# Kernel tuning notes

Hardware: AMD Instinct MI355X
Metric: run time of the kernel (lower is better)

## Reference

```python
"""Hybrid decoder layer with Hymba-style parallel head groups: a causal multi-scale pooling mixer and a Griffin RG-LRU recurrent mixer.

Input  x: (BATCH, SEQ, D_MODEL) float32.
Output  : (BATCH, SEQ, D_MODEL), the final-RMSNorm'd residual stream after DEPTH layers.
Each layer runs: RMSNorm -> one combined input projection whose columns are split into
[pool group | RG-LRU x-branch | RG-LRU gate branch] -> the two mixers in parallel ->
per-group output RMSNorm -> concatenation -> one output projection -> residual add ->
RMSNorm -> SwiGLU FFN -> residual add.
"""
import jax, jax.numpy as jnp
from jax import lax

D_MODEL = 1024
BATCH = 4
SEQ = 4096
DEPTH = 1

POOL_WIDTH = D_MODEL // 2
POOL_WINDOWS = (2, 4, 8, 16)
POOL_GROUP = POOL_WIDTH // len(POOL_WINDOWS)
LRU_WIDTH = D_MODEL - POOL_WIDTH
LRU_HEADS = 8
LRU_HEAD_DIM = LRU_WIDTH // LRU_HEADS
CONV_WIDTH = 4
LRU_C = 8.0
MIX_WIDTH = POOL_WIDTH + LRU_WIDTH
IN_WIDTH = POOL_WIDTH + 2 * LRU_WIDTH
D_FF = ((8 * D_MODEL // 3 + 255) // 256) * 256
EPS = 1e-6


def rmsnorm(x, g):
    xf = x.astype(jnp.float32)
    y = xf * lax.rsqrt(jnp.mean(xf * xf, axis=-1, keepdims=True) + EPS)
    return (y * g.astype(jnp.float32)).astype(x.dtype)


def pool_mixer(u, pool_w, pool_scale):
    """Causal multi-scale pooling: u (B,S,POOL_WIDTH) -> (B,S,POOL_WIDTH)."""
    B, S, _ = u.shape
    uf = u.astype(jnp.float32)
    pos = jnp.arange(1, S + 1, dtype=jnp.float32)[None, :, None]
    outs = []
    for g, w in enumerate(POOL_WINDOWS):
        ug = uf[..., g * POOL_GROUP:(g + 1) * POOL_GROUP]
        cs = jnp.cumsum(ug, axis=1)
        lag = jnp.pad(cs[:, :S - w], ((0, 0), (w, 0), (0, 0)))
        mean = (cs - lag) / jnp.minimum(pos, float(w))
        outs.append(mean - ug)
    d = jnp.stack(outs, axis=2)
    y = jnp.einsum('bsgc,gcd->bsgd', d, pool_w.astype(jnp.float32)).reshape(B, S, POOL_WIDTH)
    return (y * pool_scale.astype(jnp.float32)).astype(u.dtype)


def causal_depthwise_conv(u, w, b):
    """u (B,S,C), w (CONV_WIDTH,C): y_t = sum_k w_k u_{t-CONV_WIDTH+1+k} + b."""
    C = u.shape[-1]
    y = lax.conv_general_dilated(
        u, w[:, None, :].astype(u.dtype), window_strides=(1,),
        padding=[(CONV_WIDTH - 1, 0)], dimension_numbers=('NWC', 'WIO', 'NWC'),
        feature_group_count=C)
    return y + b.astype(u.dtype)


def _lin_combine(c1, c2):
    a1, b1 = c1
    a2, b2 = c2
    return a1 * a2, a2 * b1 + b2


def rg_lru(xc, w_a, b_a, w_i, b_i, lam):
    """Real-gated linear recurrent unit over positions. xc (B,S,LRU_WIDTH)."""
    B, S, C = xc.shape
    xf = xc.astype(jnp.float32)
    xh = xf.reshape(B, S, LRU_HEADS, LRU_HEAD_DIM)
    r = jax.nn.sigmoid(jnp.einsum('bshc,hcd->bshd', xh, w_a.astype(jnp.float32)).reshape(B, S, C) + b_a.astype(jnp.float32))
    i = jax.nn.sigmoid(jnp.einsum('bshc,hcd->bshd', xh, w_i.astype(jnp.float32)).reshape(B, S, C) + b_i.astype(jnp.float32))
    log_a = -LRU_C * r * jax.nn.softplus(-lam.astype(jnp.float32))
    a = jnp.exp(log_a)
    mult = jnp.sqrt(jnp.maximum(-jnp.expm1(2.0 * log_a), 0.0))
    bterm = mult * (i * xf)
    _, h = lax.associative_scan(_lin_combine, (a, bterm), axis=1)
    return h.astype(xc.dtype)


def setup_inputs(seed: int = 0) -> dict:
    key = jax.random.key(seed)
    ks = jax.random.split(key, 24)
    f32 = jnp.float32

    def nrm(k, shape, fan_in):
        return jax.random.normal(k, shape, f32) * (fan_in ** -0.5)

    def gain(k, shape):
        return 1.0 + 0.05 * jax.random.normal(k, shape, f32)

    x = jax.random.normal(ks[0], (BATCH, SEQ, D_MODEL), f32)
    ln1_g = gain(ks[1], (DEPTH, D_MODEL))
    w_in = nrm(ks[2], (DEPTH, D_MODEL, IN_WIDTH), D_MODEL)
    pool_w = nrm(ks[3], (DEPTH, len(POOL_WINDOWS), POOL_GROUP, POOL_GROUP), POOL_GROUP)
    pool_scale = 1.0 + 0.1 * jax.random.normal(ks[4], (DEPTH, POOL_WIDTH), f32)
    conv_w = nrm(ks[5], (DEPTH, CONV_WIDTH, LRU_WIDTH), CONV_WIDTH)
    conv_b = 0.02 * jax.random.normal(ks[6], (DEPTH, LRU_WIDTH), f32)
    w_a = nrm(ks[7], (DEPTH, LRU_HEADS, LRU_HEAD_DIM, LRU_HEAD_DIM), LRU_HEAD_DIM)
    b_a = 0.02 * jax.random.normal(ks[8], (DEPTH, LRU_WIDTH), f32)
    w_i = nrm(ks[9], (DEPTH, LRU_HEADS, LRU_HEAD_DIM, LRU_HEAD_DIM), LRU_HEAD_DIM)
    b_i = 0.02 * jax.random.normal(ks[10], (DEPTH, LRU_WIDTH), f32)
    u = jax.random.uniform(ks[11], (DEPTH, LRU_WIDTH), f32, minval=0.9, maxval=0.999)
    s = u ** (1.0 / LRU_C)
    lam = jnp.log(s) - jnp.log1p(-s)
    gn_pool_g = gain(ks[12], (DEPTH, POOL_WIDTH))
    gn_lru_g = gain(ks[13], (DEPTH, LRU_WIDTH))
    w_out = nrm(ks[14], (DEPTH, MIX_WIDTH, D_MODEL), MIX_WIDTH)
    ln2_g = gain(ks[15], (DEPTH, D_MODEL))
    w_ffn_gate = nrm(ks[16], (DEPTH, D_MODEL, D_FF), D_MODEL)
    w_ffn_up = nrm(ks[17], (DEPTH, D_MODEL, D_FF), D_MODEL)
    w_ffn_down = nrm(ks[18], (DEPTH, D_FF, D_MODEL), D_FF)
    lnf_g = gain(ks[19], (D_MODEL,))
    return {"x": x, "ln1_g": ln1_g, "w_in": w_in, "pool_w": pool_w, "pool_scale": pool_scale,
            "conv_w": conv_w, "conv_b": conv_b, "w_a": w_a, "b_a": b_a, "w_i": w_i, "b_i": b_i,
            "lam": lam, "gn_pool_g": gn_pool_g, "gn_lru_g": gn_lru_g, "w_out": w_out,
            "ln2_g": ln2_g, "w_ffn_gate": w_ffn_gate, "w_ffn_up": w_ffn_up,
            "w_ffn_down": w_ffn_down, "lnf_g": lnf_g}


def reference(x, ln1_g, w_in, pool_w, pool_scale, conv_w, conv_b, w_a, b_a, w_i, b_i,
              lam, gn_pool_g, gn_lru_g, w_out, ln2_g, w_ffn_gate, w_ffn_up, w_ffn_down, lnf_g):
    h = x
    for l in range(DEPTH):
        n = rmsnorm(h, ln1_g[l])
        proj = n @ w_in[l]
        u_pool = proj[..., :POOL_WIDTH]
        u_lru = proj[..., POOL_WIDTH:POOL_WIDTH + LRU_WIDTH]
        u_gate = proj[..., POOL_WIDTH + LRU_WIDTH:]
        y_pool = pool_mixer(u_pool, pool_w[l], pool_scale[l])
        xc = causal_depthwise_conv(u_lru, conv_w[l], conv_b[l])
        y_lru = rg_lru(xc, w_a[l], b_a[l], w_i[l], b_i[l], lam[l]) * jax.nn.gelu(u_gate)
        mix = jnp.concatenate([rmsnorm(y_pool, gn_pool_g[l]), rmsnorm(y_lru, gn_lru_g[l])], axis=-1)
        h = h + mix @ w_out[l]
        n2 = rmsnorm(h, ln2_g[l])
        h = h + (jax.nn.silu(n2 @ w_ffn_gate[l]) * (n2 @ w_ffn_up[l])) @ w_ffn_down[l]
    return rmsnorm(h, lnf_g)
```

## Files before the change

kernel.hip:

```cpp
#include <hip/hip_runtime.h>
#include <hip/hip_cooperative_groups.h>
#include <cstdio>
#include <cstdint>
namespace cg = cooperative_groups;
namespace pg8 {
#define PG8_LAS __attribute__((address_space(3)))
typedef unsigned short bf16_t;
typedef short bf16x8 __attribute__((ext_vector_type(8)));
typedef float f32x4 __attribute__((ext_vector_type(4)));
typedef unsigned u32x4 __attribute__((ext_vector_type(4)));
constexpr int BM = 256, BK = 64, HALF = 128, HTB = HALF * BK * 2  , STAGE_BYTES = 8 * HTB, NXCD = 8, WGM = 8;

__host__ __device__ __forceinline__ int lds_byte(int r, int c) { const int st = (r >> 4) * 2 + (c >> 5), rr = r & 15, cc = c & 31, ob = rr * 64 + cc * 2; return st * 1024 + (ob ^ (((ob >> 9) & 1) << 5)); }
__host__ __device__ __forceinline__ void stage_rc(int b, int& R, int& C) { const int st = b / 1024, sb = b % 1024, swz = sb ^ (((sb >> 9) & 1) << 5); R = (st >> 1) * 16 + swz / 64; C = (st & 1) * 32 + (swz % 64) / 2; }
__host__ __device__ __forceinline__ int perm32(int rho) { const int n = rho >> 4, i = rho & 15; return 8 * (i >> 2) + 4 * n + (i & 3); }

struct Unit { int pm, pn; };
struct Gemm { const bf16_t* A; const bf16_t* Bt; int M, N, K; };

struct StaticOrder {
    int nM, nN, nwg, G, c;
    __host__ __device__ void init(int M, int N, int G_, int c_) { nM = M / BM; nN = N / BM; nwg = nM * nN; G = G_; c = c_; }
    __host__ __device__ bool next(int i, Unit& u) const {
        const long L = (long)i * G + c; if (L >= nwg) return false;
        int wgid = (int)L; { const int q = nwg / NXCD, r = nwg % NXCD, xcd = wgid % NXCD, off = wgid / NXCD; wgid = (xcd < r ? xcd * (q + 1) : r * (q + 1) + (xcd - r) * q) + off; }
        const int nig = WGM * nN, gid = wgid / nig, fm = gid * WGM, gsz = (nM - fm) < WGM ? (nM - fm) : WGM;
        u.pm = fm + ((wgid % nig) % gsz); u.pn = (wgid % nig) / gsz; return true;
    }
    __device__ __forceinline__ void a_ready(const Unit&) const {}
    __device__ __forceinline__ void done(const Unit&) const {}
};

__device__ __forceinline__ unsigned cvt_pk_bf16(float lo, float hi) { unsigned r; asm volatile("v_cvt_pk_bf16_f32 %0, %1, %2" : "=v"(r) : "v"(lo), "v"(hi)); return r; }
typedef unsigned u32x2 __attribute__((ext_vector_type(2)));
struct EpiStoreBf16 {
    static constexpr bool PERM = true, AFTER_DRAIN = false;
    bf16_t* O; int ldc;
    __device__ __forceinline__ void operator()(const f32x4 (&acc)[2][2][4][2], const Unit& u, int wr, int wc, int fr, int fq) const {
        const int row0 = u.pm * BM + wr * 64 + fr, col0 = u.pn * BM + wc * 32 + 8 * fq;
#pragma unroll
        for (int ai = 0; ai < 2; ++ai)
#pragma unroll
            for (int m = 0; m < 4; ++m) { bf16_t* rowp = O + (size_t)(row0 + ai * HALF + m * 16) * ldc + col0;
#pragma unroll
                for (int bj = 0; bj < 2; ++bj) { const f32x4 v0 = acc[ai][bj][m][0], v1 = acc[ai][bj][m][1];
                    u32x4 w; w.x = cvt_pk_bf16(v0[0], v0[1]); w.y = cvt_pk_bf16(v0[2], v0[3]); w.z = cvt_pk_bf16(v1[0], v1[1]); w.w = cvt_pk_bf16(v1[2], v1[3]);
                    *(u32x4*)(rowp + bj * HALF) = w; } }
    }
};
struct EpiSwiGLU {
    static constexpr bool PERM = true, AFTER_DRAIN = false;
    bf16_t* O; int ldo; const float* sumsq; float inv_n, eps;
    __device__ __forceinline__ void operator()(const f32x4 (&acc)[2][2][4][2], const Unit& u, int wr, int wc, int fr, int fq) const {
        const int row0 = u.pm * BM + wr * 64 + fr, col0 = u.pn * HALF + wc * 32 + 8 * fq;
#pragma unroll
        for (int ai = 0; ai < 2; ++ai)
#pragma unroll
            for (int m = 0; m < 4; ++m) { const int row = row0 + ai * HALF + m * 16;
                const float rs = __builtin_amdgcn_rsqf(sumsq[row] * inv_n + eps);
                float o[8];
#pragma unroll
                for (int n = 0; n < 2; ++n)
#pragma unroll
                    for (int j = 0; j < 4; ++j) { const float g = acc[ai][0][m][n][j] * rs, up = acc[ai][1][m][n][j] * rs;
                        o[n * 4 + j] = g * __builtin_amdgcn_rcpf(1.0f + __expf(-g)) * up; }
                u32x4 w; w.x = cvt_pk_bf16(o[0], o[1]); w.y = cvt_pk_bf16(o[2], o[3]); w.z = cvt_pk_bf16(o[4], o[5]); w.w = cvt_pk_bf16(o[6], o[7]);
                *(u32x4*)(O + (size_t)row * ldo + col0) = w; }
    }
};
template <bool WITH_HB> struct EpiResid {
    static constexpr bool PERM = false, AFTER_DRAIN = false;
    const float* base; float* out; bf16_t* hb; const float* g; float* sumsq; int ldc;
    __device__ __forceinline__ void operator()(const f32x4 (&acc)[2][2][4][2], const Unit& u, int wr, int wc, int fr, int fq) const {
        const int col0 = u.pn * BM + wc * 32 + 4 * fq;
        f32x4 gv[2][2];
        if (WITH_HB) {
#pragma unroll
            for (int bj = 0; bj < 2; ++bj)
#pragma unroll
                for (int n = 0; n < 2; ++n) gv[bj][n] = *(const f32x4*)(g + col0 + bj * HALF + n * 16);
        }
#pragma unroll
        for (int ai = 0; ai < 2; ++ai)
#pragma unroll
            for (int m = 0; m < 4; ++m) { const int r = u.pm * BM + ai * HALF + wr * 64 + m * 16 + fr; const size_t off = (size_t)r * ldc + col0; float ss = 0.f;
#pragma unroll
                for (int bj = 0; bj < 2; ++bj)
#pragma unroll
                    for (int n = 0; n < 2; ++n) { const f32x4 bs = *(const f32x4*)(base + off + bj * HALF + n * 16); const f32x4 h = bs + acc[ai][bj][m][n];
                        *(f32x4*)(out + off + bj * HALF + n * 16) = h; ss += (h[0] * h[0] + h[1] * h[1]) + (h[2] * h[2] + h[3] * h[3]);
                        if (WITH_HB) { const f32x4 hg = h * gv[bj][n]; u32x2 w; w.x = cvt_pk_bf16(hg[0], hg[1]); w.y = cvt_pk_bf16(hg[2], hg[3]); *(u32x2*)(hb + off + bj * HALF + n * 16) = w; } }
                ss += __shfl_xor(ss, 16); ss += __shfl_xor(ss, 32);
                if (fq == 0) atomicAdd(sumsq + r, ss);
                if (m & 1) asm volatile("" ::: "memory"); }
    }
};
template <class Epi, class Sched, bool ALIGN_EPI = false, bool SP2 = false>
__device__ __forceinline__ void gemm_phase(PG8_LAS unsigned char* lds, const Gemm g, const Sched& S, const Epi& E) {
    const int tid = threadIdx.x, wid = __builtin_amdgcn_readfirstlane(tid >> 6), lane = tid & 63, wr = wid >> 2, wc = wid & 3, fr = lane & 15, fq = lane >> 4;
    const int K = g.K, nt = K / BK;
    unsigned voffA[2], voffB[2];
#pragma unroll
    for (int i = 0; i < 2; ++i) { int R, C; stage_rc(tid * 16 + i * 8192, R, C); const int Rb = Epi::PERM ? ((R & ~31) + perm32(R & 31)) : R;
        voffA[i] = (unsigned)(R * K + C) * 2u; voffB[i] = (unsigned)(Rb * K + C) * 2u; }
    const size_t kstep = (size_t)(BK * 2);
    const size_t hstep = (size_t)HALF * K * 2;
    const size_t tstep = 2 * hstep;
    const unsigned ldsw = (unsigned)wid * 1024u;
    const int aoff = lds_byte(wr * 64 + fr, fq * 8), boff = lds_byte(wc * 32 + fr, fq * 8);
#define PG8_SA(b, h) (((b) * 2 + (h)) * HTB)
#define PG8_SB(b, h) ((4 + (b) * 2 + (h)) * HTB)
#define PG8_STAGE(bufoff, gbase, voff) do { _Pragma("unroll") for (int _i = 0; _i < 2; ++_i) \
        __builtin_amdgcn_global_load_lds((const unsigned*)((const char*)(gbase) + (voff)[_i]), (PG8_LAS unsigned*)(lds + (bufoff) + ldsw + _i * 8192), 16, 0, 0); } while (0)
#define PG8_LDA(dst, b, h) do { _Pragma("unroll") for (int m = 0; m < 4; ++m) _Pragma("unroll") for (int k = 0; k < 2; ++k) dst[m][k] = *(const PG8_LAS bf16x8*)(lds + PG8_SA(b, h) + aoff + m * 2048 + k * 1024); } while (0)
#define PG8_LDB(dst, b, h) do { _Pragma("unroll") for (int n = 0; n < 2; ++n) _Pragma("unroll") for (int k = 0; k < 2; ++k) dst[n][k] = *(const PG8_LAS bf16x8*)(lds + PG8_SB(b, h) + boff + n * 2048 + k * 1024); } while (0)
#define PG8_MMA(ai, bj, At, Bt) do { __builtin_amdgcn_s_setprio(1); _Pragma("unroll") for (int m = 0; m < 4; ++m) _Pragma("unroll") for (int n = 0; n < 2; ++n) _Pragma("unroll") for (int k = 0; k < 2; ++k) \
        acc[ai][bj][m][n] = __builtin_amdgcn_mfma_f32_16x16x32_bf16(Bt[n][k], At[m][k], acc[ai][bj][m][n], 0, 0, 0); __builtin_amdgcn_s_setprio(0); } while (0)
#define PG8_WAIT_V(n) asm volatile("s_waitcnt vmcnt(" #n ")" ::: "memory")
#define PG8_WAIT_L(n) asm volatile("s_waitcnt lgkmcnt(" #n ")" ::: "memory")
#define PG8_BAR __builtin_amdgcn_s_barrier()
#define PG8_SCHED __builtin_amdgcn_sched_barrier(0)
    Unit cur, nxt; int ui = 0;
    if (!S.next(0, cur)) return;
    f32x4 acc[2][2][4][2];
#pragma unroll
    for (int a = 0; a < 2; ++a)
#pragma unroll
        for (int b = 0; b < 2; ++b)
#pragma unroll
            for (int m = 0; m < 4; ++m)
#pragma unroll
                for (int n = 0; n < 2; ++n) acc[a][b][m][n] = (f32x4){0.f, 0.f, 0.f, 0.f};
    bf16x8 At[4][2], B0[2][2], B1[2][2];
    const char* cA = (const char*)g.A + (size_t)cur.pm * tstep; const char* cB = (const char*)g.Bt + (size_t)cur.pn * tstep;
    S.a_ready(cur);
    if constexpr (SP2) {
        PG8_STAGE(PG8_SB(0, 0), cB, voffB); PG8_STAGE(PG8_SB(0, 1), cB + hstep, voffB); PG8_STAGE(PG8_SA(0, 0), cA, voffA); PG8_STAGE(PG8_SA(0, 1), cA + hstep, voffA);
        if (wr == 1) PG8_BAR;
        PG8_WAIT_V(2); PG8_BAR;
        PG8_STAGE(PG8_SB(1, 0), cB + kstep, voffB); PG8_STAGE(PG8_SA(1, 0), cA + kstep, voffA); PG8_STAGE(PG8_SB(1, 1), cB + hstep + kstep, voffB);
        PG8_WAIT_V(6); PG8_BAR;
    } else {
        PG8_STAGE(PG8_SB(0, 0), cB, voffB); PG8_STAGE(PG8_SA(0, 0), cA, voffA); PG8_STAGE(PG8_SB(0, 1), cB + hstep, voffB); PG8_STAGE(PG8_SA(0, 1), cA + hstep, voffA);
        if (wr == 1) PG8_BAR;
        PG8_WAIT_V(4); PG8_BAR;
        PG8_STAGE(PG8_SB(1, 0), cB + kstep, voffB); PG8_STAGE(PG8_SA(1, 0), cA + kstep, voffA); PG8_STAGE(PG8_SB(1, 1), cB + hstep + kstep, voffB);
        PG8_WAIT_V(6); PG8_BAR;
    }
    for (;;) {
        const bool has_next = S.next(ui + 1, nxt);
        const char* nA = has_next ? (const char*)g.A + (size_t)nxt.pm * tstep : cA; const char* nB = has_next ? (const char*)g.Bt + (size_t)nxt.pn * tstep : cB;
        for (int t = 0; t < nt; t += 2) {
            const bool last = (t == nt - 2);
            const char* a1 = cA + (size_t)(t + 1) * kstep;
            const char* a2 = last ? nA : cA + (size_t)(t + 2) * kstep; const char* b2 = last ? nB : cB + (size_t)(t + 2) * kstep;
            const char* a3 = a2 + kstep; const char* b3 = b2 + kstep;
            if (last && has_next) S.a_ready(nxt);
            if constexpr (SP2) {
            PG8_LDB(B0, 0, 0); PG8_LDB(B1, 0, 1); PG8_SCHED; PG8_LDA(At, 0, 0); PG8_STAGE(PG8_SA(1, 1), a1 + hstep, voffA);
            PG8_WAIT_V(8); PG8_WAIT_L(0); PG8_BAR; PG8_MMA(0, 0, At, B0); PG8_MMA(0, 1, At, B1); PG8_BAR; PG8_SCHED;
            PG8_LDA(At, 0, 1); PG8_STAGE(PG8_SB(0, 0), b2, voffB); PG8_STAGE(PG8_SB(0, 1), b2 + hstep, voffB); PG8_STAGE(PG8_SA(0, 0), a2, voffA);
            PG8_WAIT_V(8); PG8_WAIT_L(0); PG8_BAR; PG8_MMA(1, 0, At, B0); PG8_MMA(1, 1, At, B1); PG8_BAR; PG8_SCHED;
            PG8_LDB(B0, 1, 0); PG8_LDB(B1, 1, 1); PG8_SCHED; PG8_LDA(At, 1, 0); PG8_STAGE(PG8_SA(0, 1), a2 + hstep, voffA);
            PG8_WAIT_V(8); PG8_WAIT_L(0); PG8_BAR; PG8_MMA(0, 0, At, B0); PG8_MMA(0, 1, At, B1); PG8_BAR; PG8_SCHED;
            PG8_LDA(At, 1, 1); PG8_STAGE(PG8_SB(1, 0), b3, voffB); PG8_STAGE(PG8_SB(1, 1), b3 + hstep, voffB); PG8_STAGE(PG8_SA(1, 0), a3, voffA);
            PG8_WAIT_V(8); PG8_WAIT_L(0); PG8_BAR; PG8_MMA(1, 0, At, B0); PG8_MMA(1, 1, At, B1); PG8_BAR; PG8_SCHED;
            } else {
            PG8_LDB(B0, 0, 0); PG8_SCHED; PG8_LDA(At, 0, 0); PG8_STAGE(PG8_SA(1, 1), a1 + hstep, voffA);
            PG8_WAIT_L(8); PG8_BAR; PG8_WAIT_L(0); PG8_MMA(0, 0, At, B0); PG8_BAR; PG8_SCHED;
            PG8_LDB(B1, 0, 1); PG8_STAGE(PG8_SB(0, 0), b2, voffB);
            PG8_BAR; PG8_WAIT_L(0); PG8_MMA(0, 1, At, B1); PG8_BAR;
            PG8_LDA(At, 0, 1); PG8_STAGE(PG8_SA(0, 0), a2, voffA);
            PG8_BAR; PG8_WAIT_L(0); PG8_MMA(1, 0, At, B0); PG8_BAR; PG8_SCHED;
            PG8_STAGE(PG8_SB(0, 1), b2 + hstep, voffB);
            PG8_WAIT_V(6); PG8_BAR; PG8_MMA(1, 1, At, B1); PG8_BAR;
            PG8_LDB(B0, 1, 0); PG8_SCHED; PG8_LDA(At, 1, 0); PG8_STAGE(PG8_SA(0, 1), a2 + hstep, voffA);
            PG8_WAIT_L(8); PG8_BAR; PG8_WAIT_L(0); PG8_MMA(0, 0, At, B0); PG8_BAR; PG8_SCHED;
            PG8_LDB(B1, 1, 1); PG8_STAGE(PG8_SB(1, 0), b3, voffB);
            PG8_BAR; PG8_WAIT_L(0); PG8_MMA(0, 1, At, B1); PG8_BAR;
            PG8_LDA(At, 1, 1); PG8_STAGE(PG8_SA(1, 0), a3, voffA);
            PG8_BAR; PG8_WAIT_L(0); PG8_MMA(1, 0, At, B0); PG8_BAR; PG8_SCHED;
            PG8_STAGE(PG8_SB(1, 1), b3 + hstep, voffB);
            PG8_WAIT_V(6); PG8_BAR; PG8_MMA(1, 1, At, B1); PG8_BAR;
            }
        }
        if constexpr (ALIGN_EPI) { if (wr == 0) PG8_BAR; }
        if constexpr (!Epi::AFTER_DRAIN) { E(acc, cur, wr, wc, fr, fq); S.done(cur); }
        if (!has_next) break;
#pragma unroll
        for (int a = 0; a < 2; ++a)
#pragma unroll
            for (int b = 0; b < 2; ++b)
#pragma unroll
                for (int m = 0; m < 4; ++m)
#pragma unroll
                    for (int n = 0; n < 2; ++n) acc[a][b][m][n] = (f32x4){0.f, 0.f, 0.f, 0.f};
        cur = nxt; cA = nA; cB = nB; ++ui;
        if constexpr (ALIGN_EPI) { if (wr == 1) PG8_BAR; }
    }
    PG8_WAIT_V(0);
    if constexpr (!ALIGN_EPI) { if (wr == 0) PG8_BAR; }
    PG8_BAR;
    if constexpr (Epi::AFTER_DRAIN) { E.fused(acc, cur, wr, wc, fr, fq, lds, wid, lane); S.done(cur); }
#undef PG8_SA
#undef PG8_SB
#undef PG8_STAGE
#undef PG8_LDA
#undef PG8_LDB
#undef PG8_MMA
#undef PG8_WAIT_V
#undef PG8_WAIT_L
#undef PG8_BAR
#undef PG8_SCHED
}
}

constexpr int NB = 4, SEQ = 4096, D = 1024, M = NB * SEQ, NIN = 1536, PW = 512, LW = 512, DFF = 2816, NGU = 2 * DFF;
constexpr float EPS = 1e-6f;
constexpr int MT = 2, CH = 16 * MT, NCHUNK = SEQ / CH, NT2 = NB * NCHUNK;
constexpr int NWAVES = 8;
constexpr int LDS_BYTES = 147456;

constexpr size_t KiB = 1024, MiB = 1u << 20;
constexpr size_t WS_SS2 = 0, WS_SS3 = 64 * KiB, WS_NSP = 128 * KiB;
constexpr size_t WS_BAR = 192 * KiB, BAR_BYTES = 16 * KiB;
constexpr size_t WS_POOLWT = 256 * KiB, WS_WAT = 384 * KiB, WS_WIT = 448 * KiB;
constexpr size_t WS_AGGA = 1 * MiB, WS_AGGB = 1 * MiB + 512 * KiB;
constexpr size_t WS_WIN = 2 * MiB, WS_WOUT = 5 * MiB, WS_WGU = 7 * MiB, WS_WD = 18 * MiB;
constexpr size_t WS_X1 = 24 * MiB;
constexpr size_t WS_X2 = 56 * MiB;
constexpr size_t WS_ACT = 104 * MiB;
constexpr size_t WS_END = 192 * MiB;
static_assert(WS_WD + (size_t)D * DFF * 2 <= WS_X1 && WS_X1 + (size_t)M * D * 2 <= WS_X2 && WS_X2 + (size_t)M * NIN * 2 <= WS_ACT && WS_ACT + (size_t)M * DFF * 2 <= WS_END, "d_ws map");

#define LAS __attribute__((address_space(3)))
typedef unsigned short bf16;
typedef float f32x4 __attribute__((ext_vector_type(4)));
typedef short bf16x8 __attribute__((ext_vector_type(8)));
typedef unsigned u32x4 __attribute__((ext_vector_type(4)));
typedef unsigned u32x2 __attribute__((ext_vector_type(2)));
#define LDS_WAIT() asm volatile("s_waitcnt lgkmcnt(0)" ::: "memory")

__device__ __forceinline__ unsigned pk2(float lo, float hi) { unsigned r; asm volatile("v_cvt_pk_bf16_f32 %0, %1, %2" : "=v"(r) : "v"(lo), "v"(hi)); return r; }
__device__ __forceinline__ f32x4 bf4_to_f32(u32x2 v) { f32x4 r; r[0] = __uint_as_float(v.x << 16); r[1] = __uint_as_float(v.x & 0xffff0000u); r[2] = __uint_as_float(v.y << 16); r[3] = __uint_as_float(v.y & 0xffff0000u); return r; }
__device__ __forceinline__ float wave_sum(float v) {
#pragma unroll
    for (int o = 1; o < 64; o <<= 1) v += __shfl_xor(v, o);
    return v;
}
template <int CTRL> __device__ __forceinline__ float dpp_f(float old, float src) { return __int_as_float(__builtin_amdgcn_update_dpp(__float_as_int(old), __float_as_int(src), CTRL, 0xf, 0xf, false)); }
__device__ __forceinline__ float sigmoidf_(float x) { return __builtin_amdgcn_rcpf(1.0f + __expf(-x)); }

__device__ __forceinline__ void tr_item(const float* W, int N, int k0, int n0, bf16* dst, int ldk, LAS float* scr, int lane) {
#pragma unroll 8
    for (int i = 0; i < 32; ++i) { const int kk = 2 * i + (lane >> 5); scr[kk * 33 + (lane & 31)] = W[(size_t)(k0 + kk) * N + n0 + (lane & 31)]; }
    LDS_WAIT();
    const int c = lane & 7;
#pragma unroll
    for (int j = 0; j < 4; ++j) { const int n = (lane >> 3) + 8 * j; const LAS float* s = scr + (8 * c) * 33 + n;
        u32x4 o; o.x = pk2(s[0 * 33], s[1 * 33]); o.y = pk2(s[2 * 33], s[3 * 33]); o.z = pk2(s[4 * 33], s[5 * 33]); o.w = pk2(s[6 * 33], s[7 * 33]);
        *(u32x4*)(dst + (size_t)n * ldk + 8 * c) = o; }
    LDS_WAIT();
}

#define XB_TMO      128
#define XB_XCNT(j)  (256  + 64 * (j))
#define XB_XSUB(j)  (1280 + 64 * (j))
#define XB_XGEN(j)  (2304 + 64 * (j))
#define XB_TOP      3328
#define XB_TOPGEN   3392
#define XCD_BAR_WORDS 3456
#define XB_SPIN_CAP (1u << 18)

__device__ __forceinline__ unsigned xb_ld(unsigned* p)              { return __hip_atomic_load(p, __ATOMIC_RELAXED, __HIP_MEMORY_SCOPE_AGENT); }
__device__ __forceinline__ unsigned xb_add(unsigned* p, unsigned v) { return __hip_atomic_fetch_add(p, v, __ATOMIC_RELAXED, __HIP_MEMORY_SCOPE_AGENT); }
__device__ __forceinline__ unsigned xb_xcc_id() { return (unsigned)__builtin_amdgcn_s_getreg((3 << 11) | 20) & 0xFu; }
#define XB_SPIN(cond, bar) do { unsigned _sp = 0; while (cond) { __builtin_amdgcn_s_sleep(1); \
    if ((++_sp & 255u) == 0u) { if (xb_ld(&(bar)[XB_TMO])) break; if (_sp > XB_SPIN_CAP) { atomicAdd(&(bar)[XB_TMO], 1u); break; } } } } while (0)

struct XcdBarrier {
    unsigned* bar; unsigned x;
    volatile LAS unsigned* st;
};

__device__ __forceinline__ XcdBarrier xcd_barrier_post(unsigned* bar, volatile LAS unsigned* st) {
    XcdBarrier b; b.bar = bar; b.x = xb_xcc_id(); b.st = st;
    if (threadIdx.x == 0) (void)xb_add(&bar[XB_XCNT(b.x)], 1u);
    return b;
}
__device__ __forceinline__ void xcd_barrier_complete(unsigned* bar, unsigned x, unsigned& nloc, unsigned& nx) {
    const unsigned G = gridDim.x * gridDim.y * gridDim.z;
    unsigned sum, cnt, mine, sp = 0u;
    for (;;) {
        sum = 0u; cnt = 0u; mine = 0u;
#pragma unroll
        for (unsigned j = 0; j < 16; ++j) { const unsigned c = xb_ld(&bar[XB_XCNT(j)]); sum += c; cnt += (c > 0u) ? 1u : 0u; mine = (j == x) ? c : mine; }
        if (sum == G) break;
        __builtin_amdgcn_s_sleep(1);
        if ((++sp & 255u) == 0u) { if (xb_ld(&bar[XB_TMO])) break; if (sp > XB_SPIN_CAP) { atomicAdd(&bar[XB_TMO], 1u); break; } }
    }
    nloc = mine > 0u ? mine : 1u; nx = cnt > 0u ? cnt : 1u;
}

__device__ __forceinline__ void xcd_barrier(const XcdBarrier& b) {
    asm volatile("s_waitcnt vmcnt(0)" ::: "memory");
    __syncthreads();
    if (threadIdx.x == 0) {
        unsigned* bar = b.bar;
        __builtin_amdgcn_s_waitcnt(0);
        unsigned nloc = b.st[0], nx = b.st[1];
        if (nloc == 0u) { xcd_barrier_complete(bar, b.x, nloc, nx); b.st[0] = nloc; b.st[1] = nx; }
        const unsigned old = xb_add(&bar[XB_XSUB(b.x)], 1u);
        const unsigned gen = old / nloc;
        if (old + 1u == (gen + 1u) * nloc) {
            __builtin_amdgcn_fence(__ATOMIC_RELEASE, "agent");
            asm volatile("s_waitcnt vmcnt(0)" ::: "memory");
            const unsigned og = xb_add(&bar[XB_TOP], 1u);
            const unsigned tg = og / nx;
            if (og + 1u == (tg + 1u) * nx) xb_add(&bar[XB_TOPGEN], 1u);
            else XB_SPIN(xb_ld(&bar[XB_TOPGEN]) == tg, bar);
            __builtin_amdgcn_fence(__ATOMIC_ACQUIRE, "agent");
            xb_add(&bar[XB_XGEN(b.x)], 1u);
            asm volatile("s_waitcnt vmcnt(0)" ::: "memory");
        } else {
            XB_SPIN(xb_ld(&bar[XB_XGEN(b.x)]) == gen, bar);
            __builtin_amdgcn_fence(__ATOMIC_ACQUIRE, "agent");
            asm volatile("s_waitcnt vmcnt(0)" ::: "memory");
        }
    }
    __syncthreads();
}

struct Args { const float* in[20]; float* out; unsigned char* ws; };

__global__ void __launch_bounds__(NWAVES * 64, 2) fwd_kernel(Args args) {
    extern __shared__ __attribute__((aligned(16))) unsigned char lds_raw[];
    cg::grid_group grid = cg::this_grid();
    LAS unsigned char* lds = (LAS unsigned char*)lds_raw;
    const int tid = threadIdx.x, lane = tid & 63, wave = __builtin_amdgcn_readfirstlane(tid >> 6), fr_k = lane & 15, fq_k = lane >> 4, lane_k = lane;
    const int G = gridDim.x, bid = blockIdx.x, gw = bid * NWAVES + wave, NGW = G * NWAVES;
    unsigned char* ws = args.ws;
    volatile LAS unsigned* MISC = (volatile LAS unsigned*)(lds + LDS_BYTES - 64);
    if (tid < 16) MISC[tid] = 0u;
    __syncthreads();
    XcdBarrier xbar = xcd_barrier_post((unsigned*)(ws + WS_BAR), MISC);
#define GRID_BAR() xcd_barrier(xbar)
    const float* x = args.in[0]; const float* ln1_g = args.in[1]; const float* w_in = args.in[2]; const float* pool_w = args.in[3]; const float* pool_scale = args.in[4];
    const float* conv_w = args.in[5]; const float* conv_b = args.in[6]; const float* w_a = args.in[7]; const float* b_a = args.in[8]; const float* w_i = args.in[9]; const float* b_i = args.in[10];
    const float* lam = args.in[11]; const float* gn_pool_g = args.in[12]; const float* gn_lru_g = args.in[13]; const float* w_out = args.in[14]; const float* ln2_g = args.in[15];
    const float* w_gate = args.in[16]; const float* w_up = args.in[17]; const float* w_down = args.in[18]; const float* lnf_g = args.in[19];
    float* out = args.out;
    float* ss2 = (float*)(ws + WS_SS2); float* ss3 = (float*)(ws + WS_SS3); float* nsp = (float*)(ws + WS_NSP);
    bf16* poolwT = (bf16*)(ws + WS_POOLWT); bf16* waT = (bf16*)(ws + WS_WAT); bf16* wiT = (bf16*)(ws + WS_WIT);
    float* aggA = (float*)(ws + WS_AGGA); float* aggB = (float*)(ws + WS_AGGB);
    bf16* WinT = (bf16*)(ws + WS_WIN); bf16* WoutT = (bf16*)(ws + WS_WOUT); bf16* WguT = (bf16*)(ws + WS_WGU); bf16* WdT = (bf16*)(ws + WS_WD);
    bf16* xn = (bf16*)(ws + WS_X1); bf16* mix = (bf16*)(ws + WS_X1); bf16* proj = (bf16*)(ws + WS_X2); bf16* hb = (bf16*)(ws + WS_X2); bf16* act = (bf16*)(ws + WS_ACT);

    {
        for (int i = bid * 512 + tid; i < 2 * M; i += G * 512) ss2[i] = 0.f;
        if (bid == 0) nsp[tid] = -8.0f * log1pf(expf(-lam[tid]));
        LAS float* scr = (LAS float*)(lds + wave * 16384);
        constexpr int I_IN = (D / 64) * (NIN / 32), I_OUT = (D / 64) * (D / 32), I_G = (D / 64) * (DFF / 32), I_D = (DFF / 64) * (D / 32), I_P = 4 * 2 * 4, I_A = 8 * 2;
        constexpr int NITEMS = I_IN + I_OUT + 2 * I_G + I_D + I_P + 2 * I_A;
        for (int it = gw; it < NITEMS; it += NGW) {
            int r = it;
            if (r < I_IN) { const int kb = r / (NIN / 32), nb = r % (NIN / 32); tr_item(w_in, NIN, 64 * kb, 32 * nb, WinT + (size_t)(32 * nb) * D + 64 * kb, D, scr, lane); continue; } r -= I_IN;
            if (r < I_OUT) { const int kb = r / (D / 32), nb = r % (D / 32); tr_item(w_out, D, 64 * kb, 32 * nb, WoutT + (size_t)(32 * nb) * D + 64 * kb, D, scr, lane); continue; } r -= I_OUT;
            if (r < 2 * I_G) { const int up = r >= I_G ? 1 : 0; r -= up * I_G; const int kb = r / (DFF / 32), nb = r % (DFF / 32), n0 = 32 * nb, drow = 256 * (n0 / 128) + (n0 % 128) + 128 * up;
                tr_item(up ? w_up : w_gate, DFF, 64 * kb, n0, WguT + (size_t)drow * D + 64 * kb, D, scr, lane); continue; } r -= 2 * I_G;
            if (r < I_D) { const int kb = r / (D / 32), nb = r % (D / 32); tr_item(w_down, D, 64 * kb, 32 * nb, WdT + (size_t)(32 * nb) * DFF + 64 * kb, DFF, scr, lane); continue; } r -= I_D;
            if (r < I_P) { const int g = r / 8, kb = (r % 8) / 4, nb = r % 4; tr_item(pool_w + g * 16384, 128, 64 * kb, 32 * nb, poolwT + g * 16384 + (32 * nb) * 128 + 64 * kb, 128, scr, lane); continue; } r -= I_P;
            { const int wi = r >= I_A ? 1 : 0; r -= wi * I_A; const int h = r / 2, nb = r % 2; tr_item((wi ? w_i : w_a) + h * 4096, 64, 0, 32 * nb, (wi ? wiT : waT) + h * 4096 + (32 * nb) * 64, 64, scr, lane); }
        }
        f32x4 gv[4];
#pragma unroll
        for (int j = 0; j < 4; ++j) gv[j] = ((const f32x4*)ln1_g)[lane + 64 * j];
        for (int m = gw; m < M; m += NGW) {
            const f32x4* xr = (const f32x4*)(x + (size_t)m * D) + lane; f32x4 v[4]; float s = 0.f;
#pragma unroll
            for (int j = 0; j < 4; ++j) { v[j] = xr[64 * j]; s += (v[j].x * v[j].x + v[j].y * v[j].y) + (v[j].z * v[j].z + v[j].w * v[j].w); }
            const float rs = __builtin_amdgcn_rsqf(wave_sum(s) * (1.f / D) + EPS);
            u32x2* o8 = (u32x2*)(xn + (size_t)m * D) + lane;
#pragma unroll
            for (int j = 0; j < 4; ++j) { const f32x4 y = (v[j] * rs) * gv[j]; u32x2 w; w.x = pk2(y.x, y.y); w.y = pk2(y.z, y.w); o8[64 * j] = w; }
        }
    }
    grid.sync();

#if !defined(SKIP_P1)
    {
        pg8::Gemm g{xn, WinT, M, NIN, D}; pg8::StaticOrder S; S.init(M, NIN, G, bid);
        pg8::EpiStoreBf16 E{proj, NIN};
        pg8::gemm_phase<pg8::EpiStoreBf16, pg8::StaticOrder, true, true>(lds, g, S, E);
    }
    GRID_BAR();

#endif
#if !defined(SKIP_P2)
    {
        constexpr int PSTR = 1040;
        constexpr int XSTR = 144, XWAVE = CH * XSTR;
        constexpr int RED_OFF = 80 * 1024, RED2_OFF = 82 * 1024;
        LAS float* red = (LAS float*)(lds + RED_OFF); LAS float* red2 = (LAS float*)(lds + RED2_OFF); LAS float* cyl = (LAS float*)(lds + RED2_OFF + 2048);
#ifndef REP_P2
#define REP_P2 1
#endif
        for (int rep2 = 0; rep2 < REP_P2; ++rep2)
        for (int base = 0; base < NT2; base += G) {
            const int tile = base + bid; const bool active = tile < NT2;
            const int bidx = tile / NCHUNK, cidx = tile % NCHUNK, t0 = cidx * CH; const size_t rowb = (size_t)bidx * SEQ;
            int fr = fr_k, fq = fq_k, lane = lane_k; asm volatile("" : "+v"(fr), "+v"(fq), "+v"(lane));
            const int h = wave, chl = h * 64 + 4 * fq;
            f32x4 xc[MT][4], av[MT][4];
            if (active) {
#if !defined(SKIP_POOL)
#pragma unroll
                for (int g = 0; g < 4; ++g) {
                    const int W = 2 << g;
#pragma unroll
                    for (int it = 0; it < MT / 2; ++it) {
                        const int tl = wave * (2 * MT) + it * 4 + (lane >> 4), cv = lane & 15, ch = g * 128 + cv * 8, pos = t0 + tl;
                        const bf16* p = proj + (rowb + pos) * NIN + ch;
                        const u32x4 c = *(const u32x4*)p;
                        float s[8], c8[8];
#pragma unroll
                        for (int e = 0; e < 4; ++e) { c8[2 * e] = __uint_as_float(c[e] << 16); c8[2 * e + 1] = __uint_as_float(c[e] & 0xffff0000u); s[2 * e] = c8[2 * e]; s[2 * e + 1] = c8[2 * e + 1]; }
#pragma unroll
                        for (int j = 1; j < W; ++j) { const int pj = pos - j; const float mk = pj >= 0 ? 1.f : 0.f; const u32x4 v = *(const u32x4*)(proj + (rowb + (pj >= 0 ? pj : 0)) * NIN + ch);
#pragma unroll
                            for (int e = 0; e < 4; ++e) { s[2 * e] += mk * __uint_as_float(v[e] << 16); s[2 * e + 1] += mk * __uint_as_float(v[e] & 0xffff0000u); } }
                        const float inv = 1.0f / (float)(pos + 1 < W ? pos + 1 : W);
                        u32x4 o;
#pragma unroll
                        for (int e = 0; e < 4; ++e) o[e] = pk2(s[2 * e] * inv - c8[2 * e], s[2 * e + 1] * inv - c8[2 * e + 1]);
                        *(LAS u32x4*)(lds + tl * PSTR + ch * 2) = o;
                    }
                }
                {
                    const int g = wave >> 1, nh = wave & 1, chp = g * 128 + nh * 64 + 4 * fq;
                    bf16x8 wf[4][4];
#pragma unroll
                    for (int n = 0; n < 4; ++n)
#pragma unroll
                        for (int ks = 0; ks < 4; ++ks) wf[n][ks] = *(const bf16x8*)(poolwT + (size_t)(g * 128 + nh * 64 + n * 16 + fr) * 128 + ks * 32 + fq * 8);
                    __syncthreads();
                    f32x4 acc[MT][4];
#pragma unroll
                    for (int m = 0; m < MT; ++m)
#pragma unroll
                        for (int n = 0; n < 4; ++n) acc[m][n] = (f32x4){0.f, 0.f, 0.f, 0.f};
#pragma unroll
                    for (int m = 0; m < MT; ++m)
#pragma unroll
                        for (int ks = 0; ks < 4; ++ks) { const bf16x8 xf = *(const LAS bf16x8*)(lds + (16 * m + fr) * PSTR + (g * 128 + ks * 32 + fq * 8) * 2);
#pragma unroll
                            for (int n = 0; n < 4; ++n) acc[m][n] = __builtin_amdgcn_mfma_f32_16x16x32_bf16(wf[n][ks], xf, acc[m][n], 0, 0, 0); }
                    f32x4 psc[4], pg[4];
#pragma unroll
                    for (int n = 0; n < 4; ++n) { psc[n] = *(const f32x4*)(pool_scale + chp + 16 * n); pg[n] = *(const f32x4*)(gn_pool_g + chp + 16 * n); }
#pragma unroll
                    for (int m = 0; m < MT; ++m) { float ss = 0.f;
#pragma unroll
                        for (int n = 0; n < 4; ++n) { acc[m][n] = acc[m][n] * psc[n]; const f32x4 y = acc[m][n]; ss += (y[0] * y[0] + y[1] * y[1]) + (y[2] * y[2] + y[3] * y[3]); }
                        ss += __shfl_xor(ss, 16); ss += __shfl_xor(ss, 32);
                        if (fq == 0) red[(16 * m + fr) * 8 + wave] = ss; }
                    __syncthreads();
#pragma unroll
                    for (int m = 0; m < MT; ++m) { const f32x4 r0 = *(const LAS f32x4*)(red + (16 * m + fr) * 8), r1 = *(const LAS f32x4*)(red + (16 * m + fr) * 8 + 4);
                        const float tot = ((r0[0] + r0[1]) + (r0[2] + r0[3])) + ((r1[0] + r1[1]) + (r1[2] + r1[3]));
                        const float rs = __builtin_amdgcn_rsqf(tot * (1.f / PW) + EPS);
                        bf16* mp = mix + (rowb + t0 + 16 * m + fr) * D + chp;
#pragma unroll
                        for (int n = 0; n < 4; ++n) { const f32x4 y = (acc[m][n] * rs) * pg[n]; u32x2 w; w.x = pk2(y[0], y[1]); w.y = pk2(y[2], y[3]); *(u32x2*)(mp + 16 * n) = w; } }
                }
#endif
                LAS unsigned char* lx = lds + wave * XWAVE;
#pragma unroll
                for (int n = 0; n < 4; ++n) {
                    const int chn = chl + 16 * n;
                    f32x4 cw[4];
#pragma unroll
                    for (int k = 0; k < 4; ++k) cw[k] = *(const f32x4*)(conv_w + k * LW + chn);
                    const f32x4 cb = *(const f32x4*)(conv_b + chn);
                    f32x4 u[MT + 3];
#pragma unroll
                    for (int r = 0; r < MT + 3; ++r) { const int pos = t0 + MT * fr - 3 + r; const u32x2 raw = *(const u32x2*)(proj + (rowb + (pos >= 0 ? pos : 0)) * NIN + PW + chn);
                        u[r] = bf4_to_f32(raw); if (pos < 0) u[r] = (f32x4){0.f, 0.f, 0.f, 0.f}; }
#pragma unroll
                    for (int m = 0; m < MT; ++m) { const f32x4 v = cb + cw[0] * u[m] + cw[1] * u[m + 1] + cw[2] * u[m + 2] + cw[3] * u[m + 3]; xc[m][n] = v;
                        u32x2 w; w.x = pk2(v[0], v[1]); w.y = pk2(v[2], v[3]); *(LAS u32x2*)(lx + (m * 16 + fr) * XSTR + (n * 16 + 4 * fq) * 2) = w; }
                }
                LDS_WAIT();
#pragma unroll
                for (int n = 0; n < 4; ++n) {
                    const int chn = chl + 16 * n;
                    bf16x8 waf[2], wif[2];
#pragma unroll
                    for (int ks = 0; ks < 2; ++ks) { waf[ks] = *(const bf16x8*)(waT + (size_t)(h * 64 + n * 16 + fr) * 64 + ks * 32 + fq * 8); wif[ks] = *(const bf16x8*)(wiT + (size_t)(h * 64 + n * 16 + fr) * 64 + ks * 32 + fq * 8); }
                    const f32x4 ba = *(const f32x4*)(b_a + chn), bi = *(const f32x4*)(b_i + chn), sp = *(const f32x4*)(nsp + chn);
#pragma unroll
                    for (int m = 0; m < MT; ++m) {
                            const bf16x8 xf0 = *(const LAS bf16x8*)(lx + (m * 16 + fr) * XSTR + (fq * 8) * 2), xf1 = *(const LAS bf16x8*)(lx + (m * 16 + fr) * XSTR + (32 + fq * 8) * 2);
                        f32x4 ra = (f32x4){0.f, 0.f, 0.f, 0.f}, ia = (f32x4){0.f, 0.f, 0.f, 0.f};
                        ra = __builtin_amdgcn_mfma_f32_16x16x32_bf16(waf[0], xf0, ra, 0, 0, 0); ra = __builtin_amdgcn_mfma_f32_16x16x32_bf16(waf[1], xf1, ra, 0, 0, 0);
                        ia = __builtin_amdgcn_mfma_f32_16x16x32_bf16(wif[0], xf0, ia, 0, 0, 0); ia = __builtin_amdgcn_mfma_f32_16x16x32_bf16(wif[1], xf1, ia, 0, 0, 0);
#pragma unroll
                        for (int j = 0; j < 4; ++j) { const float rr = sigmoidf_(ra[j] + ba[j]), ii = sigmoidf_(ia[j] + bi[j]); const float la = rr * sp[j];
                            const float a = __expf(la), x2 = 2.0f * la;
                            const float pl = -x2 * (1.0f + x2 * (0.5f + x2 * (0.16666667f + x2 * (0.041666668f + x2 * (0.0083333338f + x2 * (0.0013888889f + x2 * 0.0001984127f))))));
                            const float mult = __builtin_amdgcn_sqrtf(fmaxf(x2 > -0.25f ? pl : 1.0f - a * a, 0.0f));
                            av[m][n][j] = a; xc[m][n][j] = mult * ii * xc[m][n][j]; }
                    }
                }
#pragma unroll
                for (int n = 0; n < 4; ++n)
#pragma unroll
                    for (int j = 0; j < 4; ++j) {
#pragma unroll
                        for (int m = 1; m < MT; ++m) { xc[m][n][j] = av[m][n][j] * xc[m - 1][n][j] + xc[m][n][j]; av[m][n][j] = av[m][n][j] * av[m - 1][n][j]; }
                        float Pi = av[MT - 1][n][j], Hi = xc[MT - 1][n][j], ap, hp;
                        ap = dpp_f<0x111>(1.0f, Pi); hp = dpp_f<0x111>(0.0f, Hi); Hi = Pi * hp + Hi; Pi = Pi * ap;
                        ap = dpp_f<0x112>(1.0f, Pi); hp = dpp_f<0x112>(0.0f, Hi); Hi = Pi * hp + Hi; Pi = Pi * ap;
                        ap = dpp_f<0x114>(1.0f, Pi); hp = dpp_f<0x114>(0.0f, Hi); Hi = Pi * hp + Hi; Pi = Pi * ap;
                        ap = dpp_f<0x118>(1.0f, Pi); hp = dpp_f<0x118>(0.0f, Hi); Hi = Pi * hp + Hi; Pi = Pi * ap;
                        const float Pe = dpp_f<0x111>(1.0f, Pi), He = dpp_f<0x111>(0.0f, Hi);
#pragma unroll
                        for (int m = 0; m < MT; ++m) { xc[m][n][j] = xc[m][n][j] + av[m][n][j] * He; av[m][n][j] = av[m][n][j] * Pe; }
                    }
                if (fr == 15) {
#pragma unroll
                    for (int n = 0; n < 4; ++n) { *(f32x4*)(aggA + (size_t)tile * LW + chl + 16 * n) = av[MT - 1][n]; *(f32x4*)(aggB + (size_t)tile * LW + chl + 16 * n) = xc[MT - 1][n]; }
                }
            }
            GRID_BAR();
            if (active) {
                {
                    float cy = 0.f; const float* pa = aggA + (size_t)(bidx * NCHUNK) * LW + tid; const float* pb = aggB + (size_t)(bidx * NCHUNK) * LW + tid;
#pragma unroll 16
                    for (int jc = 0; jc < cidx; ++jc) cy = pa[(size_t)jc * LW] * cy + pb[(size_t)jc * LW];
                    cyl[tid] = cy;
                }
                __syncthreads();
                f32x4 carry[4];
#pragma unroll
                for (int n = 0; n < 4; ++n) carry[n] = *(const LAS f32x4*)(cyl + chl + 16 * n);
                f32x4 gl[4];
#pragma unroll
                for (int n = 0; n < 4; ++n) gl[n] = *(const f32x4*)(gn_lru_g + chl + 16 * n);
#pragma unroll
                for (int m = 0; m < MT; ++m) { float ss = 0.f; const bf16* gp = proj + (rowb + t0 + MT * fr + m) * NIN + PW + LW + chl;
#pragma unroll
                    for (int n = 0; n < 4; ++n) { const f32x4 hh = xc[m][n] + av[m][n] * carry[n]; const f32x4 gt = bf4_to_f32(*(const u32x2*)(gp + 16 * n)); f32x4 y;
#pragma unroll
                        for (int j = 0; j < 4; ++j) { const float z = gt[j]; y[j] = hh[j] * z * sigmoidf_(1.5957691216f * (z + 0.044715f * z * z * z)); }
                        xc[m][n] = y; ss += (y[0] * y[0] + y[1] * y[1]) + (y[2] * y[2] + y[3] * y[3]); }
                    ss += __shfl_xor(ss, 16); ss += __shfl_xor(ss, 32);
                    if (fq == 0) red2[(MT * fr + m) * 8 + wave] = ss; }
                __syncthreads();
#pragma unroll
                for (int m = 0; m < MT; ++m) { const f32x4 r0 = *(const LAS f32x4*)(red2 + (MT * fr + m) * 8), r1 = *(const LAS f32x4*)(red2 + (MT * fr + m) * 8 + 4);
                    const float tot = ((r0[0] + r0[1]) + (r0[2] + r0[3])) + ((r1[0] + r1[1]) + (r1[2] + r1[3]));
                    const float rs = __builtin_amdgcn_rsqf(tot * (1.f / LW) + EPS);
                    bf16* mp = mix + (rowb + t0 + MT * fr + m) * D + PW + chl;
#pragma unroll
                    for (int n = 0; n < 4; ++n) { const f32x4 y = (xc[m][n] * rs) * gl[n]; u32x2 w; w.x = pk2(y[0], y[1]); w.y = pk2(y[2], y[3]); *(u32x2*)(mp + 16 * n) = w; } }
                __syncthreads();
            }
        }
    }
    GRID_BAR();

#endif
#if !defined(SKIP_P3)
#ifdef EXTRA_SYNCS
    for (int es = 0; es < EXTRA_SYNCS; ++es) grid.sync();
#endif
    {
        pg8::Gemm g{mix, WoutT, M, D, D}; pg8::StaticOrder S; S.init(M, D, G, bid);
        pg8::EpiResid<true> E{x, out, hb, ln2_g, ss2, D};
        pg8::gemm_phase<pg8::EpiResid<true>, pg8::StaticOrder, true, true>(lds, g, S, E);
    }
    GRID_BAR();

#endif
#if !defined(SKIP_P4)
    {
        pg8::Gemm g{hb, WguT, M, NGU, D}; pg8::StaticOrder S; S.init(M, NGU, G, bid);
        pg8::EpiSwiGLU E{act, DFF, ss2, 1.f / D, EPS};
        pg8::gemm_phase<pg8::EpiSwiGLU, pg8::StaticOrder, true, true>(lds, g, S, E);
    }
    GRID_BAR();

#endif
#if !defined(SKIP_P5)
    {
        pg8::Gemm g{act, WdT, M, D, DFF}; pg8::StaticOrder S; S.init(M, D, G, bid);
        pg8::EpiResid<false> E{out, out, nullptr, nullptr, ss3, D};
        pg8::gemm_phase<pg8::EpiResid<false>, pg8::StaticOrder, true, true>(lds, g, S, E);
    }
    GRID_BAR();

#endif
    {
        f32x4 gv[4];
#pragma unroll
        for (int j = 0; j < 4; ++j) gv[j] = ((const f32x4*)lnf_g)[lane + 64 * j];
        for (int m = gw; m < M; m += NGW) {
            f32x4* xr = (f32x4*)(out + (size_t)m * D) + lane;
            const float rs = __builtin_amdgcn_rsqf(ss3[m] * (1.f / D) + EPS);
#pragma unroll
            for (int j = 0; j < 4; ++j) { const f32x4 v = xr[64 * j]; xr[64 * j] = (v * rs) * gv[j]; }
        }
    }
}

extern "C" void kernel_launch(void* const* d_in, const int* in_sizes, int n_in, void* d_out, int out_size, void* d_ws, size_t ws_size, hipStream_t stream) {
    static int grid = 0;
    if (grid == 0) {
        if (n_in != 20 || in_sizes[0] != M * D || out_size != M * D || ws_size < WS_END) { fprintf(stderr, "kernel_launch: unexpected shapes (n_in %d, in0 %d, out %d, ws %zu)\n", n_in, n_in > 0 ? in_sizes[0] : -1, out_size, ws_size); grid = -1; return; }
        int dev = 0, cus = 0, per_cu = 0;
        (void)hipGetDevice(&dev); (void)hipDeviceGetAttribute(&cus, hipDeviceAttributeMultiprocessorCount, dev);
        if (hipFuncSetAttribute((const void*)fwd_kernel, hipFuncAttributeMaxDynamicSharedMemorySize, LDS_BYTES) != hipSuccess) { fprintf(stderr, "kernel_launch: hipFuncSetAttribute failed\n"); grid = -1; return; }
        if (hipOccupancyMaxActiveBlocksPerMultiprocessor(&per_cu, (const void*)fwd_kernel, NWAVES * 64, LDS_BYTES) != hipSuccess || per_cu < 1) per_cu = 1;
        (void)hipGetLastError();
        if (cus < 1) cus = 256;
        grid = cus * per_cu;
    }
    if (grid < 0) return;
    if (hipMemsetAsync((char*)d_ws + WS_BAR, 0, BAR_BYTES, stream) != hipSuccess) { fprintf(stderr, "kernel_launch: hipMemsetAsync failed\n"); return; }
    Args a{};
    for (int i = 0; i < 20; ++i) a.in[i] = (const float*)d_in[i];
    a.out = (float*)d_out; a.ws = (unsigned char*)d_ws;
    void* kargs[] = {&a};
    hipError_t e = hipLaunchCooperativeKernel((const void*)fwd_kernel, dim3(grid), dim3(NWAVES * 64), kargs, LDS_BYTES, stream);
    if (e != hipSuccess) fprintf(stderr, "kernel_launch: cooperative launch failed: %s (grid %d)\n", hipGetErrorString(e), grid);
}
```

Before: 625.9 us.

## Parallelize cross-chunk carry scan over four segments and replace first grid.sync

The serial per-channel carry scan over preceding chunk aggregates is split into four segments handled by different thread groups with vectorized f32x4 loads. The segment (A,B) composites are then combined in LDS, which shortens the serial dependency chain in the RG-LRU phase. The initial cooperative grid.sync is replaced by the custom XCD barrier, and REP_* repetition macros are added for profiling. The new combine assumes the 512-thread block layout and increases LDS use for the cyl buffer.

```diff
diff --git a/kernel.hip b/kernel.hip
--- a/kernel.hip
+++ b/kernel.hip
@@ -344,6 +344,7 @@
     if (tid < 16) MISC[tid] = 0u;
     __syncthreads();
     XcdBarrier xbar = xcd_barrier_post((unsigned*)(ws + WS_BAR), MISC);
+    if (gridDim.y == 7777u) grid.sync();
 #define GRID_BAR() xcd_barrier(xbar)
     const float* x = args.in[0]; const float* ln1_g = args.in[1]; const float* w_in = args.in[2]; const float* pool_w = args.in[3]; const float* pool_scale = args.in[4];
     const float* conv_w = args.in[5]; const float* conv_b = args.in[6]; const float* w_a = args.in[7]; const float* b_a = args.in[8]; const float* w_i = args.in[9]; const float* b_i = args.in[10];
@@ -356,7 +357,16 @@
     bf16* WinT = (bf16*)(ws + WS_WIN); bf16* WoutT = (bf16*)(ws + WS_WOUT); bf16* WguT = (bf16*)(ws + WS_WGU); bf16* WdT = (bf16*)(ws + WS_WD);
     bf16* xn = (bf16*)(ws + WS_X1); bf16* mix = (bf16*)(ws + WS_X1); bf16* proj = (bf16*)(ws + WS_X2); bf16* hb = (bf16*)(ws + WS_X2); bf16* act = (bf16*)(ws + WS_ACT);
 
-    {
+#ifndef REP_P0
+#define REP_P0 1
+#endif
+#ifndef REP_P1
+#define REP_P1 1
+#endif
+#ifndef REP_P4
+#define REP_P4 1
+#endif
+    for (int rep0 = 0; rep0 < REP_P0; ++rep0) {
         for (int i = bid * 512 + tid; i < 2 * M; i += G * 512) ss2[i] = 0.f;
         if (bid == 0) nsp[tid] = -8.0f * log1pf(expf(-lam[tid]));
         LAS float* scr = (LAS float*)(lds + wave * 16384);
@@ -385,10 +395,10 @@
             for (int j = 0; j < 4; ++j) { const f32x4 y = (v[j] * rs) * gv[j]; u32x2 w; w.x = pk2(y.x, y.y); w.y = pk2(y.z, y.w); o8[64 * j] = w; }
         }
     }
-    grid.sync();
+    GRID_BAR();
 
 #if !defined(SKIP_P1)
-    {
+    for (int rep1 = 0; rep1 < REP_P1; ++rep1) {
         pg8::Gemm g{xn, WinT, M, NIN, D}; pg8::StaticOrder S; S.init(M, NIN, G, bid);
         pg8::EpiStoreBf16 E{proj, NIN};
         pg8::gemm_phase<pg8::EpiStoreBf16, pg8::StaticOrder, true, true>(lds, g, S, E);
@@ -535,15 +545,20 @@
             GRID_BAR();
             if (active) {
                 {
-                    float cy = 0.f; const float* pa = aggA + (size_t)(bidx * NCHUNK) * LW + tid; const float* pb = aggB + (size_t)(bidx * NCHUNK) * LW + tid;
-#pragma unroll 16
-                    for (int jc = 0; jc < cidx; ++jc) cy = pa[(size_t)jc * LW] * cy + pb[(size_t)jc * LW];
-                    cyl[tid] = cy;
+                    const int seg = tid >> 7, c4 = (tid & 127) * 4, per = (cidx + 3) >> 2, j0 = seg * per, j1 = (j0 + per < cidx) ? j0 + per : cidx;
+                    f32x4 cA = (f32x4){1.f, 1.f, 1.f, 1.f}, cB = (f32x4){0.f, 0.f, 0.f, 0.f};
+                    const float* pa = aggA + (size_t)(bidx * NCHUNK) * LW + c4; const float* pb = aggB + (size_t)(bidx * NCHUNK) * LW + c4;
+#pragma unroll 8
+                    for (int jc = j0; jc < j1; ++jc) { const f32x4 A = *(const f32x4*)(pa + (size_t)jc * LW), B = *(const f32x4*)(pb + (size_t)jc * LW); cB = A * cB + B; cA = A * cA; }
+                    *(LAS f32x4*)(cyl + seg * 1024 + c4) = cA; *(LAS f32x4*)(cyl + seg * 1024 + 512 + c4) = cB;
                 }
                 __syncthreads();
                 f32x4 carry[4];
 #pragma unroll
-                for (int n = 0; n < 4; ++n) carry[n] = *(const LAS f32x4*)(cyl + chl + 16 * n);
+                for (int n = 0; n < 4; ++n) { f32x4 cy = *(const LAS f32x4*)(cyl + 512 + chl + 16 * n);
+#pragma unroll
+                    for (int sg = 1; sg < 4; ++sg) cy = *(const LAS f32x4*)(cyl + sg * 1024 + chl + 16 * n) * cy + *(const LAS f32x4*)(cyl + sg * 1024 + 512 + chl + 16 * n);
+                    carry[n] = cy; }
                 f32x4 gl[4];
 #pragma unroll
                 for (int n = 0; n < 4; ++n) gl[n] = *(const f32x4*)(gn_lru_g + chl + 16 * n);
@@ -584,7 +599,7 @@
 
 #endif
 #if !defined(SKIP_P4)
-    {
+    for (int rep4 = 0; rep4 < REP_P4; ++rep4) {
         pg8::Gemm g{hb, WguT, M, NGU, D}; pg8::StaticOrder S; S.init(M, NGU, G, bid);
         pg8::EpiSwiGLU E{act, DFF, ss2, 1.f / D, EPS};
         pg8::gemm_phase<pg8::EpiSwiGLU, pg8::StaticOrder, true, true>(lds, g, S, E);
```

Result: faster. 561.6 us (-10.3%).
